# Kernel optimization log

Hardware: AMD Instinct MI355X
Metric: run time of the kernel (lower is better)

The kernel has to match this reference:

```python
import jax, jax.numpy as jnp
from jax import lax
import numpy as np

D_MODEL = 1024
BATCH = 8
SEQ = 2048
DEPTH = 4
DEC_BATCH = 128
DEC_SEQ = 1
PAST_LEN = 16384

D_LRU = D_MODEL // 2
LRU_HEADS = 8
LRU_HD = D_LRU // LRU_HEADS
LRU_C = 8.0
CONV_W = 4
RET_HEADS = 4
RET_DK = D_MODEL // 16
RET_DV = 2 * RET_DK
D_RET = RET_HEADS * RET_DV
ROPE_BASE = 10000.0
SSD_HD = 64
D_SSD = D_MODEL // 2
SSD_HEADS = D_SSD // SSD_HD
SSD_GROUPS = 2
SSD_DSTATE = 128
SSD_CONV_DIM = D_SSD + 2 * SSD_GROUPS * SSD_DSTATE
D_MIX = D_LRU + D_RET + D_SSD
IN_SIZES = (D_LRU, D_LRU, RET_HEADS * RET_DK, RET_HEADS * RET_DK, D_RET, D_RET, D_SSD, SSD_CONV_DIM, SSD_HEADS)
D_IN = 2 * D_LRU + 2 * RET_HEADS * RET_DK + 2 * D_RET + D_SSD + SSD_CONV_DIM + SSD_HEADS
CHUNK = 128
D_FF = 128 * ((8 * D_MODEL // 3 + 127) // 128)
FFN_CONV_W = 3
EPS = 1e-6


def _rmsnorm(x, g):
    xf = x.astype(jnp.float32)
    y = xf * lax.rsqrt(jnp.mean(xf * xf, axis=-1, keepdims=True) + EPS)
    return (y * g.astype(jnp.float32)).astype(x.dtype)


def _split_cols(t, sizes):
    out, start = [], 0
    for s in sizes:
        out.append(t[..., start:start + s])
        start += s
    return out


def _chunk_len(L):
    return CHUNK if L % CHUNK == 0 else L


def _causal_dwconv(x, prev, w, b):
    W = w.shape[0]
    L = x.shape[1]
    xp = jnp.concatenate([prev.astype(x.dtype), x], axis=1)
    y = b
    for k in range(W):
        y = y + w[k] * xp[:, k:k + L]
    return y, xp[:, L:]


def _lin_combine(c1, c2):
    a1, b1 = c1
    a2, b2 = c2
    return a1 * a2, a2 * b1 + b2


def _rg_lru(xc, h0, wr, br, wi, bi, lam):
    f32 = jnp.float32
    bsz, L, _ = xc.shape
    xf = xc.astype(f32)
    xh = xf.reshape(bsz, L, LRU_HEADS, LRU_HD)
    r = jax.nn.sigmoid(jnp.einsum('blhi,hij->blhj', xh, wr.astype(f32)).reshape(bsz, L, D_LRU) + br.astype(f32))
    ig = jax.nn.sigmoid(jnp.einsum('blhi,hij->blhj', xh, wi.astype(f32)).reshape(bsz, L, D_LRU) + bi.astype(f32))
    log_a = -LRU_C * r * jax.nn.softplus(-lam.astype(f32))
    a = jnp.exp(log_a)
    b = jnp.sqrt(-jnp.expm1(2.0 * log_a)) * (ig * xf)
    b = b.at[:, 0].add(a[:, 0] * h0.astype(f32))
    _, h = lax.associative_scan(_lin_combine, (a, b), axis=1)
    return h, h[:, -1]


def _rotary(x, pos):
    half = x.shape[-1] // 2
    freqs = ROPE_BASE ** (-jnp.arange(half, dtype=jnp.float32) / half)
    ang = pos.astype(jnp.float32)[:, None] * freqs[None, :]
    cos = jnp.cos(ang)[None, :, None, :]
    sin = jnp.sin(ang)[None, :, None, :]
    xf = x.astype(jnp.float32)
    x1, x2 = xf[..., :half], xf[..., half:]
    return jnp.concatenate([x1 * cos - x2 * sin, x1 * sin + x2 * cos], axis=-1)


def _retention(q, k, v, s0):
    f32 = jnp.float32
    bsz, L, H, _ = q.shape
    C = _chunk_len(L)
    nc = L // C
    log_g = jnp.log1p(-jnp.exp2(-5.0 - jnp.arange(H, dtype=f32)))
    idx = jnp.arange(C, dtype=f32)
    diff = idx[:, None] - idx[None, :]
    decay = jnp.exp(jnp.where(diff[None] >= 0, diff[None] * log_g[:, None, None], -jnp.inf))
    q_dec = jnp.exp((idx[None, :] + 1.0) * log_g[:, None])[..., None]
    k_dec = jnp.exp((C - 1.0 - idx[None, :]) * log_g[:, None])[..., None]
    c_dec = jnp.exp(C * log_g)[:, None, None]

    def to_chunks(t):
        t = t.astype(f32).reshape(bsz, nc, C, H, t.shape[-1])
        return jnp.moveaxis(t, 1, 0).transpose(0, 1, 3, 2, 4)

    def step(s, inp):
        qb, kb, vb = inp
        scores = jnp.einsum('bhik,bhjk->bhij', qb, kb) * decay
        o = jnp.einsum('bhij,bhjv->bhiv', scores, vb) + jnp.einsum('bhik,bhkv->bhiv', qb * q_dec, s)
        s = s * c_dec + jnp.einsum('bhjk,bhjv->bhkv', kb * k_dec, vb)
        return s, o

    s, o = lax.scan(step, s0.astype(f32), (to_chunks(q), to_chunks(k), to_chunks(v)))
    o = o.transpose(1, 0, 3, 2, 4).reshape(bsz, L, H, v.shape[-1])
    return o, s


def _ssd(x, dt, a, bm, cm, s0):
    f32 = jnp.float32
    bsz, L = x.shape[:2]
    C = _chunk_len(L)
    nc = L // C
    R = SSD_HEADS // SSD_GROUPS
    mv = lambda t: jnp.moveaxis(t, 1, 0)
    xf = mv(x.astype(f32).reshape(bsz, nc, C, SSD_GROUPS, R, SSD_HD))
    dtf = dt.astype(f32).reshape(bsz, nc, C, SSD_GROUPS, R)
    daf = mv(dtf * a.astype(f32).reshape(SSD_GROUPS, R))
    dtf = mv(dtf)
    bf = mv(bm.astype(f32).reshape(bsz, nc, C, SSD_GROUPS, SSD_DSTATE))
    cf = mv(cm.astype(f32).reshape(bsz, nc, C, SSD_GROUPS, SSD_DSTATE))
    causal = jnp.tril(jnp.ones((C, C), dtype=bool))[None, :, :, None, None]

    def step(s, inp):
        xb, dtb, dab, bb, cb = inp
        cum = jnp.cumsum(dab, axis=1)
        seg = cum[:, :, None] - cum[:, None, :]
        lmask = jnp.exp(jnp.where(causal, seg, -jnp.inf))
        cbw = jnp.einsum('bign,bjgn->bijg', cb, bb)
        wgt = cbw[..., None] * lmask * dtb[:, None]
        y = jnp.einsum('bijgr,bjgrp->bigrp', wgt, xb)
        y = y + jnp.einsum('bign,bgrpn->bigrp', cb, s) * jnp.exp(cum)[..., None]
        wlast = jnp.exp(cum[:, -1:] - cum) * dtb
        s = s * jnp.exp(cum[:, -1])[..., None, None] + jnp.einsum('bjgr,bjgrp,bjgn->bgrpn', wlast, xb, bb)
        return s, y

    s0f = s0.astype(f32).reshape(bsz, SSD_GROUPS, R, SSD_HD, SSD_DSTATE)
    s, y = lax.scan(step, s0f, (xf, dtf, daf, bf, cf))
    y = jnp.moveaxis(y, 0, 1).reshape(bsz, L, SSD_HEADS, SSD_HD)
    return y, s.reshape(bsz, SSD_HEADS, SSD_HD, SSD_DSTATE)


def _layer_stack(x, pos, st_lru_conv, st_lru_h, st_ret, st_ssd_conv, st_ssd, st_ffn_conv, w):
    f32 = jnp.float32
    bsz, L, _ = x.shape
    refs = (st_lru_conv, st_lru_h, st_ret, st_ssd_conv, st_ssd, st_ffn_conv)
    new = [[] for _ in refs]
    for l in range(DEPTH):
        h = _rmsnorm(x, w['norm_mix_g'][l])
        proj = jnp.einsum('bld,de->ble', h, w['w_in'][l])
        lru_x, lru_gate, r_q, r_k, r_v, r_g, s_z, s_xbc, s_dt = _split_cols(proj, IN_SIZES)
        xc, lru_buf = _causal_dwconv(lru_x, st_lru_conv[l], w['lru_conv_w'][l], w['lru_conv_b'][l])
        h_lru, lru_last = _rg_lru(xc, st_lru_h[l], w['lru_wr'][l], w['lru_br'][l], w['lru_wi'][l], w['lru_bi'][l], w['lru_lambda'][l])
        y_a = h_lru.astype(x.dtype) * jax.nn.gelu(lru_gate)
        q = _rotary(r_q.reshape(bsz, L, RET_HEADS, RET_DK), pos)
        k = _rotary(r_k.reshape(bsz, L, RET_HEADS, RET_DK), pos) * (RET_DK ** -0.5)
        v = r_v.reshape(bsz, L, RET_HEADS, RET_DV)
        o, ret_last = _retention(q, k, v, st_ret[l])
        o = _rmsnorm(o, w['ret_norm_g'][l]).astype(x.dtype).reshape(bsz, L, D_RET)
        y_b = jax.nn.silu(r_g) * o
        xbc, ssd_buf = _causal_dwconv(s_xbc, st_ssd_conv[l], w['ssd_conv_w'][l], w['ssd_conv_b'][l])
        xbc = jax.nn.silu(xbc)
        xs, bm, cm = _split_cols(xbc, (D_SSD, SSD_GROUPS * SSD_DSTATE, SSD_GROUPS * SSD_DSTATE))
        dt = jax.nn.softplus(s_dt.astype(f32) + w['ssd_dt_bias'][l].astype(f32))
        a = -jnp.exp(w['ssd_a_log'][l].astype(f32))
        ys, ssd_last = _ssd(xs, dt, a, bm.reshape(bsz, L, SSD_GROUPS, SSD_DSTATE), cm.reshape(bsz, L, SSD_GROUPS, SSD_DSTATE), st_ssd[l])
        ys = ys + w['ssd_d'][l].astype(f32)[:, None] * xs.astype(f32).reshape(bsz, L, SSD_HEADS, SSD_HD)
        gated = ys * jax.nn.silu(s_z.astype(f32)).reshape(bsz, L, SSD_HEADS, SSD_HD)
        gated = gated.reshape(bsz, L, SSD_GROUPS, D_SSD // SSD_GROUPS)
        y_c = _rmsnorm(gated, w['ssd_norm_g'][l].reshape(SSD_GROUPS, D_SSD // SSD_GROUPS)).astype(x.dtype).reshape(bsz, L, D_SSD)
        mix = jnp.concatenate([y_a, y_b, y_c], axis=-1)
        x = x + jnp.einsum('blm,md->bld', mix, w['w_out'][l])
        h = _rmsnorm(x, w['norm_ffn_g'][l])
        gu = jnp.einsum('bld,df->blf', h, w['ffn_w_up'][l])
        gate, up = gu[..., :D_FF], gu[..., D_FF:]
        gate, ffn_buf = _causal_dwconv(gate, st_ffn_conv[l], w['ffn_conv_w'][l], w['ffn_conv_b'][l])
        x = x + jnp.einsum('blf,fd->bld', jax.nn.gelu(gate) * up, w['ffn_w_down'][l])
        for lst, val, ref in zip(new, (lru_buf, lru_last, ret_last, ssd_buf, ssd_last, ffn_buf), refs):
            lst.append(val.astype(ref.dtype))
    y = _rmsnorm(x, w['norm_final_g'])
    return y, [jnp.stack(s, axis=0) for s in new]


def setup_inputs(seed: int = 0) -> dict:
    key = jax.random.key(seed)
    ks = iter(jax.random.split(key, 48))
    f32 = jnp.float32

    def nrm(shape, scale):
        return jax.random.normal(next(ks), shape, f32) * scale

    x_prompt = nrm((BATCH, SEQ, D_MODEL), 1.0)
    x_sample = nrm((DEC_BATCH, DEC_SEQ, D_MODEL), 1.0)
    state_lru_conv = nrm((DEPTH, DEC_BATCH, CONV_W - 1, D_LRU), 1.0)
    state_lru_h = nrm((DEPTH, DEC_BATCH, D_LRU), 0.5)
    state_ret = nrm((DEPTH, DEC_BATCH, RET_HEADS, RET_DK, RET_DV), 0.5)
# ... rest of the reference not shown
```

## Files before the change

### kernel.hip

```cpp
#include <hip/hip_runtime.h>
#include <hip/hip_cooperative_groups.h>
#include <cstdio>
namespace cg = cooperative_groups;

#define LAS __attribute__((address_space(3)))
typedef unsigned short bf16_t;
typedef short bf16x8 __attribute__((ext_vector_type(8)));
typedef short s16x4 __attribute__((ext_vector_type(4)));
typedef float f32x4 __attribute__((ext_vector_type(4)));
typedef float f32x2 __attribute__((ext_vector_type(2)));
typedef unsigned u32x4 __attribute__((ext_vector_type(4)));
typedef unsigned u32x2 __attribute__((ext_vector_type(2)));

constexpr int DM = 1024, NB = 8, SEQ = 2048, DEPTH = 4, NS = 128;
constexpr int TP = NB * SEQ;
constexpr int TT = TP + NS;
constexpr int DLRU = 512, DIN = 4104, NPROJ = 4096, DMIX = 1536, DFF = 2816, DGU = 5632;
constexpr int NCH = 32;
constexpr float EPS = 1e-6f;
constexpr int PC_LX = 0, PC_LG = 512, PC_Q = 1024, PC_K = 1280, PC_V = 1536, PC_RG = 2048, PC_Z = 2560, PC_XBC = 3072;

constexpr size_t O_Y = 0;
constexpr size_t O_LCP = (size_t)TT * DM;
constexpr size_t O_LCS = O_LCP + (size_t)DEPTH * NB * 3 * 512;
// ... 321 lines not shown
#pragma unroll
            for (int bj = 0; bj < 2; ++bj)
#pragma unroll
                for (int m = 0; m < 4; ++m)
#pragma unroll
                    for (int n = 0; n < 2; ++n) s += acc[ai][bj][m][n][0] + acc[ai][bj][m][n][1] + acc[ai][bj][m][n][2] + acc[ai][bj][m][n][3];
        if (s != s) C[0] = s;
    }
};
}

template <int K, int MODE  >
__device__ __forceinline__ void thin_gemm(LAS unsigned char* lds, const bf16_t* A, const bf16_t* Bt, int N, void* out, int ldc, bf16_t* xb, u64* rss) {
    const int tid = TIDX, wid = tid >> 6, lane = tid & 63, fr = lane & 15, fq = lane >> 4;
    constexpr int KW = K / 8, STEPS = KW / 32;
    const int ntask = (N / 16) * 8;
    LAS f32x4* red = (LAS f32x4*)lds;
    const int per = (ntask + (int)gridDim.x - 1) / (int)gridDim.x, t0 = blockIdx.x * per, t1 = min(ntask, t0 + per);
    for (int base = t0; base < t1; base += 8) {
        const int nr = min(8, t1 - base);
#pragma unroll (STEPS <= 4 ? 4 : 2)
        for (int i = 0; i < nr; ++i) {
            const int t = base + i, ct = t >> 3, rt = t & 7;
            const bf16_t* ap = A + (size_t)(rt * 16 + fr) * K + wid * KW + 8 * fq;
            const bf16_t* bp = Bt + (size_t)(ct * 16 + fr) * K + wid * KW + 8 * fq;
            bf16x8 a[STEPS], b[STEPS];
#pragma unroll
            for (int s = 0; s < STEPS; ++s) { a[s] = *(const bf16x8*)(ap + 32 * s); b[s] = *(const bf16x8*)(bp + 32 * s); }
            f32x4 acc = {0.f, 0.f, 0.f, 0.f};
#pragma unroll
            for (int s = 0; s < STEPS; ++s) acc = MFMA(b[s], a[s], acc);
            red[(i * 8 + wid) * 64 + lane] = acc;
        }
        __syncthreads();
        if (wid < nr) {
            const int t = base + wid, ct = t >> 3, rt = t & 7;
            f32x4 s = red[(wid * 8) * 64 + lane];
#pragma unroll
            for (int w = 1; w < 8; ++w) s = s + red[(wid * 8 + w) * 64 + lane];
            const int row = rt * 16 + fr, col = ct * 16 + 4 * fq;
            if (MODE == 0) { const float rs = rstd_fix(rss[row]);
                u32x2 w2; w2.x = pk2(s[0] * rs, s[1] * rs); w2.y = pk2(s[2] * rs, s[3] * rs); *(u32x2*)((bf16_t*)out + (size_t)row * ldc + col) = w2; }
            else { u32x2* pp = (u32x2*)(xb + (size_t)row * ldc + col); float o[4]; unpack4(*pp, o);
                u32x2 w2; w2.x = pk2(o[0] + s[0], o[1] + s[1]); w2.y = pk2(o[2] + s[2], o[3] + s[3]); *pp = w2;
                unpack4(w2, o);
                float ss = o[0] * o[0] + o[1] * o[1] + o[2] * o[2] + o[3] * o[3];
                ss += shfl_xor_(ss, 16, lane); ss += shfl_xor_(ss, 32, lane);
                if (fq == 0) atomicAdd(rss + row, ss_fix(ss)); }
        }
        __syncthreads();
    }
}

__device__ __forceinline__ void thin_gemm_act(LAS unsigned char* lds, const bf16_t* A, const bf16_t* Bt, const u64* rss, const float* cw, const float* cb, const float* st, float* fo, bf16_t* act, int c0, int cnt) {
    const int tid = TIDX, wid = tid >> 6, lane = tid & 63, fr = lane & 15, fq = lane >> 4;
    constexpr int K = DM, KW = K / 8, STEPS = KW / 32;
    const int ntask = (DFF / 16) * 8;
    LAS f32x4* red = (LAS f32x4*)lds;
    if ((int)blockIdx.x < c0) return;
    const int per = (ntask + cnt - 1) / cnt, t0 = ((int)blockIdx.x - c0) * per, t1 = min(ntask, t0 + per);
    for (int base = t0; base < t1; base += 8) {
        const int nr = min(8, t1 - base);
#pragma unroll 2
        for (int i = 0; i < nr; ++i) {
            const int t = base + i, ft = t >> 3, rt = t & 7;
            const int f = ft * 16 + fr, wrow = 256 * (f >> 7) + (f & 127);
            const bf16_t* ap = A + (size_t)(rt * 16 + fr) * K + wid * KW + 8 * fq;
            const bf16_t* bg = Bt + (size_t)wrow * K + wid * KW + 8 * fq;
            const bf16_t* bu = bg + (size_t)128 * K;
            bf16x8 a[STEPS], b1[STEPS], b2[STEPS];
#pragma unroll
            for (int s = 0; s < STEPS; ++s) { a[s] = *(const bf16x8*)(ap + 32 * s); b1[s] = *(const bf16x8*)(bg + 32 * s); b2[s] = *(const bf16x8*)(bu + 32 * s); }
            f32x4 ag = {0.f, 0.f, 0.f, 0.f}, au = {0.f, 0.f, 0.f, 0.f};
#pragma unroll
            for (int s = 0; s < STEPS; ++s) { ag = MFMA(b1[s], a[s], ag); au = MFMA(b2[s], a[s], au); }
            red[(i * 8 + wid) * 64 + lane] = ag; red[4096 + (i * 8 + wid) * 64 + lane] = au;
        }
        __syncthreads();
        if (wid < nr) {
            const int t = base + wid, ft = t >> 3, rt = t & 7;
            f32x4 g = red[(wid * 8) * 64 + lane], up = red[4096 + (wid * 8) * 64 + lane];
#pragma unroll
            for (int w = 1; w < 8; ++w) { g = g + red[(wid * 8 + w) * 64 + lane]; up = up + red[4096 + (wid * 8 + w) * 64 + lane]; }
            const int s = rt * 16 + fr, f = ft * 16 + 4 * fq;
            const float rs = rstd_fix(rss[s]);
            g = g * rs; up = up * rs;
            const f32x4 p0 = *(const f32x4*)(st + ((size_t)s * 2 + 0) * DFF + f), p1 = *(const f32x4*)(st + ((size_t)s * 2 + 1) * DFF + f);
            const f32x4 c0 = *(const f32x4*)(cw + f), c1 = *(const f32x4*)(cw + DFF + f), c2 = *(const f32x4*)(cw + 2 * DFF + f), cbv = *(const f32x4*)(cb + f);
            float o[4];
#pragma unroll
            for (int e = 0; e < 4; ++e) o[e] = geluf_(cbv[e] + c0[e] * p0[e] + c1[e] * p1[e] + c2[e] * g[e]) * up[e];
            u32x2 w2; w2.x = pk2(o[0], o[1]); w2.y = pk2(o[2], o[3]); *(u32x2*)(act + (size_t)s * DFF + f) = w2;
            *(f32x4*)(fo + ((size_t)s * 2 + 0) * DFF + f) = p1; *(f32x4*)(fo + ((size_t)s * 2 + 1) * DFF + f) = g;
        }
        __syncthreads();
    }
}
__device__ __forceinline__ void act_fixup(const Params& p, int l, int pm) {
    const bf16_t* gs01 = (const bf16_t*)(p.ws + W_GS01); const bf16_t* us01 = (const bf16_t*)(p.ws + W_US01); const bf16_t* gs23 = (const bf16_t*)(p.ws + W_GS23);
    bf16_t* act = (bf16_t*)(p.ws + W_DS);
    const float* cw = p.in[27] + (size_t)l * 3 * DFF; const float* cb = p.in[28] + (size_t)l * DFF;
    const int tid = TIDX;
    constexpr int NU = 8 * (DFF / 8), NK = (NU + 511) / 512;
    u32x4 rg[NK], ru[NK], r1[NK], r2[NK];
#pragma unroll
    for (int k = 0; k < NK; ++k) {
        const int idx = tid + 512 * k;
        rg[k] = ru[k] = r1[k] = r2[k] = (u32x4){0u, 0u, 0u, 0u};
        if (idx < NU) {
            const int rsel = idx / (DFF / 8), c0 = (idx % (DFF / 8)) * 8, blk = pm * 4 + (rsel >> 1), rr = rsel & 1;
            const bool seq0 = (blk & 31) == 0;
            rg[k] = *(const u32x4*)(gs01 + ((size_t)blk * 2 + rr) * DFF + c0);
            ru[k] = *(const u32x4*)(us01 + ((size_t)blk * 2 + rr) * DFF + c0);
            if (rr == 0) { if (!seq0) { r1[k] = *(const u32x4*)(gs23 + ((size_t)(blk - 1) * 2 + 1) * DFF + c0); r2[k] = *(const u32x4*)(gs23 + ((size_t)(blk - 1) * 2 + 0) * DFF + c0); } }
            else { r1[k] = *(const u32x4*)(gs01 + ((size_t)blk * 2 + 0) * DFF + c0); if (!seq0) r2[k] = *(const u32x4*)(gs23 + ((size_t)(blk - 1) * 2 + 1) * DFF + c0); }
        }
    }
#pragma unroll
    for (int k = 0; k < NK; ++k) {
        const int idx = tid + 512 * k;
        if (idx < NU) {
            const int rsel = idx / (DFF / 8), c0 = (idx % (DFF / 8)) * 8, blk = pm * 4 + (rsel >> 1), rr = rsel & 1;
            float g[8], up[8], g1[8], g2[8], o[8];
            unpack8(rg[k], g); unpack8(ru[k], up); unpack8(r1[k], g1); unpack8(r2[k], g2);
#pragma unroll
            for (int e = 0; e < 8; ++e) o[e] = geluf_(cb[c0 + e] + cw[c0 + e] * g2[e] + cw[DFF + c0 + e] * g1[e] + cw[2 * DFF + c0 + e] * g[e]) * up[e];
            *(u32x4*)(act + ((size_t)blk * 64 + rr) * DFF + c0) = pack8(o);
        }
    }
}

constexpr int TILES_L = 3520;
constexpr int SLACK_TILES = 12;
template <class MAP>
__device__ __forceinline__ void convert_tiles(const Params& p, LAS unsigned char* lds, int first_grp, int ngrp, int stride, MAP&& map) {
    const int tid = TIDX;
    LAS float* tl = (LAS float*)lds;
    for (int grp = first_grp; grp < ngrp; grp += stride) {
        const float* src[4]; bf16_t* dst[4]; int Ks[4], ldns[4]; const float* gs[4];
        f32x4 v[4][2];
#pragma unroll
        for (int q = 0; q < 4; ++q) {
            const int idx = map(grp * 4 + q);
            const int l = idx / TILES_L; int r = idx % TILES_L;
            int kt, nt;
            if (r < 1024) { gs[q] = p.in[8] + l * DM; src[q] = p.in[9] + (size_t)l * DM * DIN; ldns[q] = DIN; Ks[q] = DM; dst[q] = (bf16_t*)(p.ws + W_WIN) + (size_t)l * NPROJ * DM; nt = r % 64; kt = r / 64; }
            else if (r < 1408) { r -= 1024; gs[q] = nullptr; src[q] = p.in[24] + (size_t)l * DMIX * DM; ldns[q] = DM; Ks[q] = DMIX; dst[q] = (bf16_t*)(p.ws + W_WOUT) + (size_t)l * DM * DMIX; nt = r % 16; kt = r / 16; }
            else if (r < 2816) { r -= 1408; gs[q] = p.in[25] + l * DM; src[q] = p.in[26] + (size_t)l * DM * DGU; ldns[q] = DGU; Ks[q] = DM; dst[q] = (bf16_t*)(p.ws + W_WUP) + (size_t)l * DGU * DM; nt = r % 88; kt = r / 88; }
            else { r -= 2816; gs[q] = nullptr; src[q] = p.in[29] + (size_t)l * DFF * DM; ldns[q] = DM; Ks[q] = DFF; dst[q] = (bf16_t*)(p.ws + W_WDOWN) + (size_t)l * DM * DFF; nt = r % 16; kt = r / 16; }
            int drow = nt * 64;
            if (ldns[q] == DGU) { const int f = drow < DFF ? drow : drow - DFF; drow = 256 * (f >> 7) + (f & 127) + (drow < DFF ? 0 : 128); }
            src[q] += (size_t)(kt * 64) * ldns[q] + nt * 64; dst[q] += (size_t)drow * Ks[q] + kt * 64;
#pragma unroll
            for (int ps = 0; ps < 2; ++ps) { v[q][ps] = *(const f32x4*)(src[q] + (size_t)((tid >> 4) + ps * 32) * ldns[q] + (tid & 15) * 4); if (gs[q]) v[q][ps] = v[q][ps] * gs[q][kt * 64 + (tid >> 4) + ps * 32]; }
        }
#pragma unroll
        for (int q = 0; q < 4; ++q)
#pragma unroll
            for (int ps = 0; ps < 2; ++ps) { LAS float* t = tl + q * 4160 + ((tid >> 4) + ps * 32) * 65 + (tid & 15) * 4; t[0] = v[q][ps][0]; t[1] = v[q][ps][1]; t[2] = v[q][ps][2]; t[3] = v[q][ps][3]; }
        __syncthreads();
#pragma unroll
        for (int q = 0; q < 4; ++q) {
            const int n = tid >> 3, kq = tid & 7;
            float f[8];
#pragma unroll
            for (int e = 0; e < 8; ++e) f[e] = tl[q * 4160 + (8 * kq + e) * 65 + n];
            *(u32x4*)(dst[q] + (size_t)n * Ks[q] + 8 * kq) = pack8(f);
        }
        __syncthreads();
    }
}
__device__ __forceinline__ int slack_r0() { return gridDim.x == 256 ? 128 * SLACK_TILES : 0; }

__device__ void phase_prep(const Params& p, LAS unsigned char* lds) {
    const int tid = TIDX;
    {
        const int r0 = slack_r0(), span = TILES_L - r0, n = TILES_L + (DEPTH - 1) * span;
        convert_tiles(p, lds, blockIdx.x, n / 4, gridDim.x, [=](int j) { if (j < TILES_L) return j; const int jj = j - TILES_L; return (1 + jj / span) * TILES_L + r0 + jj % span; });
    }
    const int gt = blockIdx.x * 512 + tid, gn = gridDim.x * 512;
    {
        bf16_t* wrT = (bf16_t*)(p.ws + W_LRUW); bf16_t* wiT = wrT + DEPTH * 8 * 64 * 64;
        for (int i = gt; i < DEPTH * 8 * 64 * 64; i += gn) {
            const int lh = i >> 12, j = (i >> 6) & 63, ii = i & 63;
            wrT[i] = f2bf(p.in[12][(size_t)lh * 4096 + ii * 64 + j]);
            wiT[i] = f2bf(p.in[14][(size_t)lh * 4096 + ii * 64 + j]);
        }
    }
    {
        float* rc = (float*)(p.ws + W_ROPE); float* rs = rc + 2049 * 32;
        for (int i = gt; i < 2049 * 32; i += gn) {
            const int pos = (i >> 5) < 2048 ? (i >> 5) : 16384; const int d = i & 31;
            const float freq = powf(10000.f, -(float)d / 32.f);
            const float ang = (float)pos * freq;
            rc[i] = cosf(ang); rs[i] = sinf(ang);
        }
    }
    {
        bf16_t* wdt = (bf16_t*)(p.ws + W_WDT);
        for (int i = gt; i < DEPTH * 16 * DM; i += gn) {
            const int l = i >> 14, j = (i >> 10) & 15, k = i & 1023;
            wdt[i] = j < 8 ? f2bf(p.in[8][l * DM + k] * p.in[9][((size_t)l * DM + k) * DIN + NPROJ + j]) : (bf16_t)0;
        }
    }
    {
        u64* rss = (u64*)(p.ws + W_RSS);
        for (int i = gt; i < 8 * TT; i += gn) rss[TT + i] = 0ull;
    }
    {
        const int wid = tid >> 6, lane = tid & 63;
        bf16_t* xb = (bf16_t*)(p.ws + W_XB); u64* rss = (u64*)(p.ws + W_RSS);
        const int nw = gridDim.x * 8;
        for (int row0 = blockIdx.x * 8 + wid; row0 < TT; row0 += 4 * nw) {
            f32x4 v[4][4];
#pragma unroll
            for (int r = 0; r < 4; ++r) { const int row = row0 + r * nw; const float* src = row < TP ? p.in[0] + (size_t)row * DM : p.in[1] + (size_t)(row - TP) * DM;
#pragma unroll
                for (int i = 0; i < 4; ++i) v[r][i] = row < TT ? *(const f32x4*)(src + i * 256 + lane * 4) : (f32x4){0.f, 0.f, 0.f, 0.f}; }
#pragma unroll
            for (int r = 0; r < 4; ++r) { const int row = row0 + r * nw; float ss = 0.f;
                if (row < TT) {
#pragma unroll
                    for (int i = 0; i < 4; ++i) { u32x2 w; w.x = pk2(v[r][i][0], v[r][i][1]); w.y = pk2(v[r][i][2], v[r][i][3]); *(u32x2*)(xb + (size_t)row * DM + i * 256 + lane * 4) = w;
                        float o[4]; unpack4(w, o); ss += o[0] * o[0] + o[1] * o[1] + o[2] * o[2] + o[3] * o[3]; }
                }
                ss = wave_sum(ss, lane);
                if (lane == 0 && row < TT) rss[row] = ss_fix(ss);
            }
        }
    }
}

__device__ void phase_dt(const Params& p, int l) {
    const int tid = TIDX, wid = tid >> 6, lane = tid & 63, fr = lane & 15, fq = lane >> 4;
    const bf16_t* xb = (const bf16_t*)(p.ws + W_XB); const bf16_t* wdt = (const bf16_t*)(p.ws + W_WDT) + (size_t)l * 16 * DM;
    const u64* rss = (const u64*)(p.ws + W_RSS) + (size_t)(2 * l) * TT; float* dtraw = (float*)(p.ws + W_DT);
    for (int tile = blockIdx.x * 8 + wid; tile < TT / 16; tile += gridDim.x * 8) {
        const bf16_t* ap = xb + (size_t)(tile * 16 + fr) * DM + 8 * fq; const bf16_t* bp = wdt + (size_t)fr * DM + 8 * fq;
        f32x4 acc = {0.f, 0.f, 0.f, 0.f};
#pragma unroll 16
        for (int s = 0; s < 32; ++s) acc = MFMA(*(const bf16x8*)(bp + 32 * s), *(const bf16x8*)(ap + 32 * s), acc);
        const int row = tile * 16 + fr;
        if (fq < 2) { const float rs = rstd_fix(rss[row]); *(f32x4*)(dtraw + (size_t)row * 8 + 4 * fq) = acc * rs; }
    }
}

__device__ void phase_final(const Params& p) {
    const int tid = TIDX, wid = tid >> 6, lane = tid & 63;
    const bf16_t* xb = (const bf16_t*)(p.ws + W_XB);
    const float* g = p.in[30];
    f32x4 g4[4];
#pragma unroll
    for (int i = 0; i < 4; ++i) g4[i] = *(const f32x4*)(g + i * 256 + lane * 4);
    const int nw = gridDim.x * 8;
    for (int row0 = blockIdx.x * 8 + wid; row0 < TT; row0 += 4 * nw) {
        u32x2 raw[4][4];
#pragma unroll
        for (int r = 0; r < 4; ++r) { const int row = row0 + r * nw;
#pragma unroll
            for (int i = 0; i < 4; ++i) raw[r][i] = row < TT ? *(const u32x2*)(xb + (size_t)row * DM + i * 256 + lane * 4) : (u32x2){0u, 0u}; }
#pragma unroll
        for (int r = 0; r < 4; ++r) { const int row = row0 + r * nw;
            f32x4 v[4]; float ss = 0.f;
#pragma unroll
            for (int i = 0; i < 4; ++i) { float o[4]; unpack4(raw[r][i], o); v[i] = (f32x4){o[0], o[1], o[2], o[3]}; ss += o[0] * o[0] + o[1] * o[1] + o[2] * o[2] + o[3] * o[3]; }
            ss = wave_sum(ss, lane);
            const float rstd = rsqrtf(ss * (1.f / DM) + EPS);
            if (row < TT) {
#pragma unroll
                for (int i = 0; i < 4; ++i) *(f32x4*)(p.out + (size_t)row * DM + i * 256 + lane * 4) = v[i] * rstd * g4[i];
            }
        }
    }
}


__device__ __forceinline__ float ret_logg(int h) { return log1pf(-exp2f(-5.f - (float)h)); }

template <class CM, class F>
__device__ __forceinline__ void conv64(const bf16_t* proj, int row0, int tseq0, int pc0, const float* cw, const float* cb, int C, int nchunks, CM&& chmap, F&& emit) {
    for (int u = TIDX; u < nchunks * 8; u += 512) {
        const int q = u % nchunks, seg = u / nchunks, c = chmap(q), j0 = seg * 8;
        const bf16_t* src = proj + (size_t)(row0 + j0) * NPROJ + pc0 + c;
        u32x4 raw[11];
        if (tseq0 + j0 == 0) { raw[0] = (u32x4){0u, 0u, 0u, 0u}; raw[1] = raw[0]; raw[2] = raw[0]; }
        else { raw[0] = *(const u32x4*)(src - 3 * NPROJ); raw[1] = *(const u32x4*)(src - 2 * NPROJ); raw[2] = *(const u32x4*)(src - NPROJ); }
#pragma unroll
        for (int j = 0; j < 8; ++j) raw[3 + j] = *(const u32x4*)(src + (size_t)j * NPROJ);
        float w0[8], w1[8], w2[8], w3[8], bb[8];
#pragma unroll
        for (int e = 0; e < 8; ++e) { w0[e] = cw[c + e]; w1[e] = cw[C + c + e]; w2[e] = cw[2 * C + c + e]; w3[e] = cw[3 * C + c + e]; bb[e] = cb[c + e]; }
        float h3[8], h2[8], h1[8];
        unpack8(raw[0], h3); unpack8(raw[1], h2); unpack8(raw[2], h1);
#pragma unroll
        for (int j = 0; j < 8; ++j) {
            float cur[8], y[8];
            unpack8(raw[3 + j], cur);
#pragma unroll
            for (int e = 0; e < 8; ++e) y[e] = bb[e] + w0[e] * h3[e] + w1[e] * h2[e] + w2[e] * h1[e] + w3[e] * cur[e];
            emit(j0 + j, q, c, y);
#pragma unroll
            for (int e = 0; e < 8; ++e) { h3[e] = h2[e]; h2[e] = h1[e]; h1[e] = cur[e]; }
        }
    }
}

__device__ __forceinline__ void rot16(const bf16_t* src, const float* rc, const float* rs, float scale, LAS bf16_t* dst) {
    float x1[16], x2[16], o1[16], o2[16];
    unpack8(*(const u32x4*)src, x1); unpack8(*(const u32x4*)(src + 8), x1 + 8);
    unpack8(*(const u32x4*)(src + 32), x2); unpack8(*(const u32x4*)(src + 40), x2 + 8);
#pragma unroll
    for (int e = 0; e < 16; ++e) { const float c = rc[e], s = rs[e]; o1[e] = (x1[e] * c - x2[e] * s) * scale; o2[e] = (x1[e] * s + x2[e] * c) * scale; }
    *(LAS u32x4*)dst = pack8(o1); *(LAS u32x4*)(dst + 8) = pack8(o1 + 8);
    *(LAS u32x4*)(dst + 32) = pack8(o2); *(LAS u32x4*)(dst + 40) = pack8(o2 + 8);
}

__device__ void ret_m1(const Params& p, LAS unsigned char* lds, int b, int c) {
    const int tid = TIDX, wid = tid >> 6, lane = tid & 63, fr = lane & 15, fq = lane >> 4;
    const bf16_t* proj = (const bf16_t*)(p.ws + W_PROJ);
    const float* rc = (const float*)(p.ws + W_ROPE); const float* rs = rc + 2049 * 32;
    float* dS = (float*)(p.ws + W_DS);
    LAS bf16_t* Kt = (LAS bf16_t*)lds;
    LAS bf16_t* Vt = (LAS bf16_t*)(lds + 33792);
// ... 393 lines not shown
#pragma unroll
            for (int kk = 0; kk < 2; ++kk) a1 = MFMA(frag_tr(X, 72, kk * 32, pt * 16, fr, fq), Yp[kk], a1);
#pragma unroll
            for (int kk = 0; kk < 4; ++kk) a2 = MFMA(frag_row(S, 136, pt * 16, kk * 32, fr, fq), Yc[kk], a2);
            const int pp = pt * 16 + 4 * fq;
            float xv[4], zv[4]; unpack4(*(const LAS u32x2*)(X + irow * 72 + pp), xv);
            unpack4(zraw[pt], zv);
            f32x4 r;
#pragma unroll
            for (int i = 0; i < 4; ++i) { const float y = a1[i] + ecum * a2[i] + Dh * xv[i]; r[i] = y * siluf_(zv[i]); ssq += r[i] * r[i]; }
            gy[pr][pt] = r;
        }
        __syncthreads();
    }
    f32x4 ngv[2][4];
#pragma unroll
    for (int pr = 0; pr < 2; ++pr)
#pragma unroll
        for (int pt = 0; pt < 4; ++pt) ngv[pr][pt] = *(const f32x4*)(p.in[23] + l * 512 + g * 256 + (2 * pr + hh) * 64 + pt * 16 + 4 * fq);
    ssq += shfl_xor_(ssq, 16, lane); ssq += shfl_xor_(ssq, 32, lane);
    if (fq == 0) ssqb[irow * 2 + hh] = ssq;
    __syncthreads();
    const float rstd = rsqrtf((ssqb[irow * 2] + ssqb[irow * 2 + 1]) * (1.f / 256.f) + EPS);
#pragma unroll
    for (int pr = 0; pr < 2; ++pr)
#pragma unroll
        for (int pt = 0; pt < 4; ++pt) {
            const int chn = g * 256 + (2 * pr + hh) * 64 + pt * 16 + 4 * fq;
            const f32x4 ng = ngv[pr][pt];
            u32x2 w; w.x = pk2(gy[pr][pt][0] * rstd * ng[0], gy[pr][pt][1] * rstd * ng[1]); w.y = pk2(gy[pr][pt][2] * rstd * ng[2], gy[pr][pt][3] * rstd * ng[3]);
            *(u32x2*)(mix + t * DMIX + 1024 + chn) = w;
        }
    __syncthreads();
}

__device__ void sample_item(const Params& p, LAS unsigned char* lds, int l, int s, int g) {
    const int tid = TIDX, wid = tid >> 6, lane = tid & 63;
    const bf16_t* proj = (const bf16_t*)(p.ws + W_PROJ);
    bf16_t* mix = (bf16_t*)(p.ws + W_HB);
    const size_t t = TP + s;
    const bf16_t* prow = proj + t * NPROJ;
    LAS float* sv = (LAS float*)lds;
    LAS float* sdt = sv + 512;
    LAS float* gy = sv + 520;
    LAS float* sq = sv + 776;
    LAS float* ro = sv + 1032;
    LAS float* sxc = sv + 2304;
    f32x4 ssd0[4][4], ret0[2][4];
    {
        const int n4 = (tid & 31) * 4, pr = tid >> 5;
#pragma unroll
        for (int hl = 0; hl < 4; ++hl)
#pragma unroll
            for (int ps = 0; ps < 4; ++ps) ssd0[hl][ps] = *(const f32x4*)(p.in[6] + ((size_t)(l * NS + s) * 8 + 4 * g + hl) * 8192 + (ps * 16 + pr) * 128 + n4);
#pragma unroll
        for (int hh = 0; hh < 2; ++hh)
#pragma unroll
            for (int ps = 0; ps < 4; ++ps) ret0[hh][ps] = *(const f32x4*)(p.in[4] + ((size_t)(l * NS + s) * 4 + 2 * g + hh) * 8192 + (ps * 16 + pr) * 128 + n4);
    }
    {
        const int ch = tid < 256 ? g * 256 + tid : (tid < 384 ? 512 + g * 128 + (tid - 256) : 768 + g * 128 + (tid - 384));
        const float* cw = p.in[18] + (size_t)l * 4 * 1024; const float* st = p.in[5] + (size_t)(l * NS + s) * 3 * 1024;
        const float cur = bf2f(prow[PC_XBC + ch]);
        const float s0 = st[ch], s1 = st[1024 + ch], s2 = st[2048 + ch];
        const float y = p.in[19][l * 1024 + ch] + cw[ch] * s0 + cw[1024 + ch] * s1 + cw[2048 + ch] * s2 + cw[3072 + ch] * cur;
        sv[tid] = siluf_(y);
        float* so = p.out + O_SCS + (size_t)(l * NS + s) * 3 * 1024;
        so[ch] = s1; so[1024 + ch] = s2; so[2048 + ch] = cur;
        if (tid < 4) {
            const int h = 4 * g + tid;
            const float dt = softplusf_(((const float*)(p.ws + W_DT))[t * 8 + h] + p.in[20][l * 8 + h]);
            sdt[tid] = dt; sdt[4 + tid] = fexp_(-dt * fexp_(p.in[21][l * 8 + h]));
        }
    }
    __syncthreads();
    {
        const int n4 = (tid & 31) * 4, pr = tid >> 5;
        const f32x4 bv = *(const LAS f32x4*)(sv + 256 + n4), cv = *(const LAS f32x4*)(sv + 384 + n4);
        float part[4][4]; bf16_t zr[4][4];
#pragma unroll
        for (int hl = 0; hl < 4; ++hl)
#pragma unroll
            for (int ps = 0; ps < 4; ++ps) zr[hl][ps] = prow[PC_Z + (4 * g + hl) * 64 + ps * 16 + pr];
#pragma unroll
        for (int hl = 0; hl < 4; ++hl) {
            const int h = 4 * g + hl;
            const float dt = sdt[hl], eda = sdt[4 + hl];
            float* S1 = p.out + O_SS + ((size_t)(l * NS + s) * 8 + h) * 8192;
#pragma unroll
            for (int ps = 0; ps < 4; ++ps) {
                const int pp = ps * 16 + pr;
                const float xp = sv[hl * 64 + pp];
                const f32x4 sn = ssd0[hl][ps] * eda + bv * (dt * xp);
                *(f32x4*)(S1 + pp * 128 + n4) = sn;
                part[hl][ps] = cv[0] * sn[0] + cv[1] * sn[1] + cv[2] * sn[2] + cv[3] * sn[3];
            }
        }
#pragma unroll
        for (int o = 16; o >= 1; o >>= 1)
#pragma unroll
            for (int hl = 0; hl < 4; ++hl)
#pragma unroll
                for (int ps = 0; ps < 4; ++ps) part[hl][ps] += shfl_xor_(part[hl][ps], o, lane);
        if ((tid & 31) == 0) {
#pragma unroll
            for (int hl = 0; hl < 4; ++hl)
#pragma unroll
                for (int ps = 0; ps < 4; ++ps) { const int pp = ps * 16 + pr; const float y = part[hl][ps] + p.in[22][l * 8 + 4 * g + hl] * sv[hl * 64 + pp]; gy[hl * 64 + pp] = y * siluf_(bf2f(zr[hl][ps])); }
        }
    }
    __syncthreads();
    {
        const f32x4 v = *(const LAS f32x4*)(gy + lane * 4);
        const float ssq = wave_sum(v[0] * v[0] + v[1] * v[1] + v[2] * v[2] + v[3] * v[3], lane);
        const float rstd = rsqrtf(ssq * (1.f / 256.f) + EPS);
        if (tid < 256) mix[t * DMIX + 1024 + g * 256 + tid] = f2bf(gy[tid] * rstd * p.in[23][l * 512 + g * 256 + tid]);
    }
    if (tid < 128) {
        const int hh = tid >> 6, w = (tid >> 5) & 1, d = tid & 31, h = 2 * g + hh;
        const int col = (w ? PC_K : PC_Q) + h * 64;
        const float x1 = bf2f(prow[col + d]), x2 = bf2f(prow[col + 32 + d]);
        const float* rc = (const float*)(p.ws + W_ROPE); const float* rs = rc + 2049 * 32;
        const float cs = rc[2048 * 32 + d], sn = rs[2048 * 32 + d], sc = w ? 0.125f : 1.f;
        sq[w * 128 + hh * 64 + d] = (x1 * cs - x2 * sn) * sc; sq[w * 128 + hh * 64 + 32 + d] = (x1 * sn + x2 * cs) * sc;
    }
    __syncthreads();
#pragma unroll
    for (int hh = 0; hh < 2; ++hh) {
        const int h = 2 * g + hh;
        const float gh = 1.f - exp2f(-5.f - (float)h);
        const int v4 = (tid & 31) * 4, kr = tid >> 5;
        float vv[4]; unpack4(*(const u32x2*)(prow + PC_V + h * 128 + v4), vv);
        const float* S0 = p.in[4] + ((size_t)(l * NS + s) * 4 + h) * 8192; float* S1 = p.out + O_RS + ((size_t)(l * NS + s) * 4 + h) * 8192;
        f32x4 part = {0.f, 0.f, 0.f, 0.f};
#pragma unroll
        for (int ps = 0; ps < 4; ++ps) {
            const int k = ps * 16 + kr;
            const float kk = sq[128 + hh * 64 + k], qq = sq[hh * 64 + k];
            const f32x4 s0 = ret0[hh][ps];
            f32x4 sn; sn[0] = gh * s0[0] + kk * vv[0]; sn[1] = gh * s0[1] + kk * vv[1]; sn[2] = gh * s0[2] + kk * vv[2]; sn[3] = gh * s0[3] + kk * vv[3];
            *(f32x4*)(S1 + k * 128 + v4) = sn;
            part = part + sn * qq;
        }
#pragma unroll
        for (int i = 0; i < 4; ++i) part[i] += shfl_xor_(part[i], 32, lane);
        if (lane < 32) *(LAS f32x4*)(ro + wid * 128 + v4) = part;
        __syncthreads();
        if (tid < 128) {
            float o = 0.f;
#pragma unroll
            for (int w = 0; w < 8; ++w) o += ro[w * 128 + tid];
            float ssq = wave_sum(o * o, lane);
            ro[1024 + tid] = o; if (lane == 0) ro[1152 + wid] = ssq;
        }
        __syncthreads();
        if (tid < 128) {
            const float rstd = rsqrtf((ro[1152] + ro[1153]) * (1.f / 128.f) + EPS);
            const float o = ro[1024 + tid];
            mix[t * DMIX + 512 + h * 128 + tid] = f2bf(siluf_(bf2f(prow[PC_RG + h * 128 + tid])) * (o * rstd * p.in[17][l * 512 + h * 128 + tid]));
        }
        __syncthreads();
    }
    if (tid < 256) {
        const int ch = 256 * g + tid;
        const float* cw = p.in[10] + (size_t)l * 4 * 512; const float* st = p.in[2] + (size_t)(l * NS + s) * 3 * 512;
        const float cur = bf2f(prow[PC_LX + ch]);
        const float s0 = st[ch], s1 = st[512 + ch], s2 = st[1024 + ch];
        sxc[tid] = p.in[11][l * 512 + ch] + cw[ch] * s0 + cw[512 + ch] * s1 + cw[1024 + ch] * s2 + cw[1536 + ch] * cur;
        float* so = p.out + O_LCS + (size_t)(l * NS + s) * 3 * 512;
        so[ch] = s1; so[512 + ch] = s2; so[1024 + ch] = cur;
    }
    __syncthreads();
    if (tid < 256) {
        const int j = tid & 63, hl = tid >> 6, h = 4 * g + hl, ch = h * 64 + j;
        const float* wr = p.in[12] + (size_t)(l * 8 + h) * 4096; const float* wi = p.in[14] + (size_t)(l * 8 + h) * 4096;
        float r = 0.f, ig = 0.f;
        for (int i = 0; i < 64; ++i) { const float xv = sxc[hl * 64 + i]; r += xv * wr[i * 64 + j]; ig += xv * wi[i * 64 + j]; }
        r = sigmoidf_(r + p.in[13][l * 512 + ch]); ig = sigmoidf_(ig + p.in[15][l * 512 + ch]);
        const float sp = log1pf(fexp_(-p.in[16][l * 512 + ch]));
        const float la = -8.f * r * sp, a = fexp_(la);
        const float hn = a * p.in[3][(size_t)(l * NS + s) * 512 + ch] + __builtin_amdgcn_sqrtf(fmaxf(-expm1f(2.f * la), 0.f)) * ig * sxc[tid];
        p.out[O_LHS + (size_t)(l * NS + s) * 512 + ch] = hn;
        mix[t * DMIX + ch] = f2bf(hn * geluf_(bf2f(prow[PC_LG + ch])));
    }
    __syncthreads();
}

#ifndef ITMASK
#define ITMASK 0xFF
#endif
#define IT_EN(x) (((ITMASK) >> (x)) & 1)
#ifndef REP_ITEM
#define REP_ITEM 0
#endif
// ... 66 lines not shown
            const unsigned og = xb_add(&bar[XB_TOP], 1u);
            const unsigned tg = og / nx;
            if (og + 1u == (tg + 1u) * nx) xb_add(&bar[XB_TOPGEN], 1u);
            else XB_SPIN(xb_ld(&bar[XB_TOPGEN]) == tg, bar);
            __builtin_amdgcn_fence(__ATOMIC_ACQUIRE, "agent");
            xb_add(&bar[XB_XGEN(b.x)], 1u);
            asm volatile("s_waitcnt vmcnt(0)" ::: "memory");
        } else {
            XB_SPIN(xb_ld(&bar[XB_XGEN(b.x)]) == gen, bar);
            __builtin_amdgcn_fence(__ATOMIC_ACQUIRE, "agent");
            asm volatile("s_waitcnt vmcnt(0)" ::: "memory");
        }
    }
    __syncthreads();
}

constexpr int NPHASE = 2 + 7 * DEPTH;
#ifndef PHMASK
#define PHMASK 0xFFF
#endif
#define PH_EN(x) (((PHMASK) >> (x)) & 1)
__device__ __forceinline__ void run_phase(const Params& p, LAS unsigned char* lds, int ph) {
    if (ph == 0) { if (PH_EN(10)) phase_prep(p, lds); return; }
    if (ph == NPHASE - 1) { if (PH_EN(11)) phase_final(p); return; }
    const int l = (ph - 1) / 7, s = (ph - 1) % 7;
    bf16_t* mix = (bf16_t*)(p.ws + W_HB); bf16_t* xb = (bf16_t*)(p.ws + W_XB); bf16_t* big = (bf16_t*)(p.ws + W_PROJ); bf16_t* act = (bf16_t*)(p.ws + W_DS);
    u64* rss = (u64*)(p.ws + W_RSS);
    pg8::StaticOrder S;
    switch (s) {
    case 0: if (PH_EN(1)) {
        const bf16_t* W = (const bf16_t*)(p.ws + W_WIN) + (size_t)l * NPROJ * DM;
        const u64* r = rss + (size_t)(2 * l) * TT;
        S.init(TP, NPROJ, gridDim.x, blockIdx.x);
        pg8::gemm_phase(lds, pg8::Gemm{xb, W, TP, NPROJ, DM}, S, pg8::EpiBf16{big, NPROJ, r});
        phase_dt(p, l);
        thin_gemm<DM, 0>(lds, xb + (size_t)TP * DM, W, NPROJ, big + (size_t)TP * NPROJ, NPROJ, nullptr, (u64*)r + TP);
    } break;
    case 1: if (PH_EN(2)) phase_m1(p, lds, l); break;
    case 2: if (PH_EN(3)) phase_m15(p, l); break;
    case 3: if (PH_EN(4)) phase_m2(p, lds, l); break;
    case 4: if (PH_EN(5)) {
        const bf16_t* W = (const bf16_t*)(p.ws + W_WOUT) + (size_t)l * DM * DMIX;
        u64* r = rss + (size_t)(2 * l + 1) * TT;
        S.init(TP, DM, gridDim.x, blockIdx.x);
        pg8::gemm_phase(lds, pg8::Gemm{mix, W, TP, DM, DMIX}, S, pg8::EpiResid{DM, xb, r});
        thin_gemm<DMIX, 1>(lds, mix + (size_t)TP * DMIX, W, DM, nullptr, DM, xb + (size_t)TP * DM, r + TP);
    } break;
    case 5: if (PH_EN(7)) {
        const bf16_t* W = (const bf16_t*)(p.ws + W_WUP) + (size_t)l * DGU * DM;
        const u64* r = rss + (size_t)(2 * l + 1) * TT;
        const float* cw = p.in[27] + (size_t)l * 3 * DFF; const float* cb = p.in[28] + (size_t)l * DFF;
        S.init(TP, DGU, gridDim.x, blockIdx.x);
        pg8::gemm_phase(lds, pg8::Gemm{xb, W, TP, DGU, DM}, S, pg8::EpiAct{act, r, cw, cb, (bf16_t*)(p.ws + W_GS01), (bf16_t*)(p.ws + W_US01), (bf16_t*)(p.ws + W_GS23), p.out + O_FCP + (size_t)l * NB * 2 * DFF});
        const bool split = gridDim.x == 256;
        if (split && l + 1 < DEPTH && blockIdx.x >= 128) {
            const int base = (l + 1) * TILES_L + ((int)blockIdx.x - 128) * SLACK_TILES;
            convert_tiles(p, lds, 0, SLACK_TILES / 4, 1, [=](int j) { return base + j; });
        }
        thin_gemm_act(lds, xb + (size_t)TP * DM, W, r + TP, cw, cb, p.in[7] + (size_t)l * NS * 2 * DFF, p.out + O_FCS + (size_t)l * NS * 2 * DFF, act + (size_t)TP * DFF, split ? 128 : 0, split ? 128 : (int)gridDim.x);
    } break;
    case 6: if (PH_EN(9)) {
        const bf16_t* W = (const bf16_t*)(p.ws + W_WDOWN) + (size_t)l * DM * DFF;
        u64* r = rss + (size_t)(2 * l + 2) * TT;
        S.init(TP, DM, gridDim.x, blockIdx.x);
        { pg8::Unit uu; for (int i = 0; S.next(i, uu); ++i) act_fixup(p, l, uu.pm); __threadfence(); __syncthreads(); }
        pg8::gemm_phase(lds, pg8::Gemm{act, W, TP, DM, DFF}, S, pg8::EpiResid{DM, xb, r});
        thin_gemm<DFF, 1>(lds, act + (size_t)TP * DFF, W, DM, nullptr, DM, xb + (size_t)TP * DM, r + TP);
    } break;
    }
}

__global__ void __launch_bounds__(512, 2) mega(Params p, int ph0, int ph1, int coop) {
    extern __shared__ __attribute__((aligned(16))) unsigned char shm[];
    LAS unsigned char* lds = (LAS unsigned char*)shm;
    cg::grid_group grid = cg::this_grid();
    volatile LAS unsigned* st = (volatile LAS unsigned*)(lds + LDS_BYTES);
    if (threadIdx.x < 4) st[threadIdx.x] = 0u;
    __syncthreads();
    XcdBarrier xb = xcd_barrier_post((unsigned*)(p.ws + W_BAR), st);
    for (int ph = ph0; ph < ph1; ++ph) {
        int reps = 1;
#ifdef REP_MASK
        { const int s = (ph == 0) ? 10 : (ph == NPHASE - 1 ? 11 : (ph - 1) % 7); if ((REP_MASK >> s) & 1) reps = 2; }
#endif
        for (int r = 0; r < reps; ++r) { run_phase(p, lds, ph); if (reps > 1) __syncthreads(); }
        if (coop && ph + 1 < ph1) {
            if (coop == 2) grid.sync();
            xcd_barrier(xb);
#ifdef REP_SYNC
            xcd_barrier(xb);
#endif
        }
    }
}

extern "C" void kernel_launch(void* const* d_in, const int* in_sizes, int n_in, void* d_out, int out_size, void* d_ws, size_t ws_size, hipStream_t stream) {
    static int grid_blocks = 0;
    if (!grid_blocks) {
        int dev = 0, cus = 0, per_cu = 0;
        hipGetDevice(&dev);
        hipDeviceGetAttribute(&cus, hipDeviceAttributeMultiprocessorCount, dev);
        hipFuncSetAttribute((const void*)mega, hipFuncAttributeMaxDynamicSharedMemorySize, LDS_BYTES + 16);
        hipOccupancyMaxActiveBlocksPerMultiprocessor(&per_cu, (const void*)mega, 512, LDS_BYTES + 16);
        if (per_cu < 1) per_cu = 1;
        grid_blocks = cus * per_cu;
        if (grid_blocks > 256) grid_blocks = 256;
        if (ws_size < W_END) fprintf(stderr, "kernel_launch: workspace too small: %zu < %zu\n", ws_size, (size_t)W_END);
    }
    Params p{};
    for (int i = 0; i < 31; ++i) p.in[i] = (const float*)d_in[i];
    p.out = (float*)d_out; p.ws = (unsigned char*)d_ws;
    hipMemsetAsync((unsigned char*)d_ws + W_BAR, 0, XCD_BAR_WORDS * 4, stream);
// ... 6 lines not shown
```

Before: 3.663 ms.

## Drop slack-block weight conversion overlap and use nontemporal loads/stores for streaming data

Removes the scheme where, during the FFN up-projection phase, half the blocks converted the next layer's weight tiles to bf16 while the other half ran the sample-token thin GEMM. All weight conversion now happens up front in the prep phase, and the thin GEMM spreads across the whole grid again. Streaming reads and writes of inputs, final outputs and the recurrent states also become nontemporal loads and stores, to avoid polluting the caches. The trade is that the overlap between conversion and layer compute is lost, and the prep phase grows longer.

Result: no change. 3.605 ms (-1.6%).

```diff
diff --git a/kernel.hip b/kernel.hip
--- a/kernel.hip
+++ b/kernel.hip
@@ -397,13 +397,12 @@
     }
 }
 
-__device__ __forceinline__ void thin_gemm_act(LAS unsigned char* lds, const bf16_t* A, const bf16_t* Bt, const u64* rss, const float* cw, const float* cb, const float* st, float* fo, bf16_t* act, int c0, int cnt) {
+__device__ __forceinline__ void thin_gemm_act(LAS unsigned char* lds, const bf16_t* A, const bf16_t* Bt, const u64* rss, const float* cw, const float* cb, const float* st, float* fo, bf16_t* act) {
     const int tid = TIDX, wid = tid >> 6, lane = tid & 63, fr = lane & 15, fq = lane >> 4;
     constexpr int K = DM, KW = K / 8, STEPS = KW / 32;
     const int ntask = (DFF / 16) * 8;
     LAS f32x4* red = (LAS f32x4*)lds;
-    if ((int)blockIdx.x < c0) return;
-    const int per = (ntask + cnt - 1) / cnt, t0 = ((int)blockIdx.x - c0) * per, t1 = min(ntask, t0 + per);
+    const int per = (ntask + (int)gridDim.x - 1) / (int)gridDim.x, t0 = blockIdx.x * per, t1 = min(ntask, t0 + per);
     for (int base = t0; base < t1; base += 8) {
         const int nr = min(8, t1 - base);
 #pragma unroll 2
@@ -475,19 +474,16 @@
     }
 }
 
-constexpr int TILES_L = 3520;
-constexpr int SLACK_TILES = 12;
-template <class MAP>
-__device__ __forceinline__ void convert_tiles(const Params& p, LAS unsigned char* lds, int first_grp, int ngrp, int stride, MAP&& map) {
+__device__ void phase_prep(const Params& p, LAS unsigned char* lds) {
     const int tid = TIDX;
     LAS float* tl = (LAS float*)lds;
-    for (int grp = first_grp; grp < ngrp; grp += stride) {
+    for (int grp = blockIdx.x; grp < DEPTH * 3520 / 4; grp += gridDim.x) {
         const float* src[4]; bf16_t* dst[4]; int Ks[4], ldns[4]; const float* gs[4];
         f32x4 v[4][2];
 #pragma unroll
         for (int q = 0; q < 4; ++q) {
-            const int idx = map(grp * 4 + q);
-            const int l = idx / TILES_L; int r = idx % TILES_L;
+            const int idx = grp * 4 + q;
+            const int l = idx / 3520; int r = idx % 3520;
             int kt, nt;
             if (r < 1024) { gs[q] = p.in[8] + l * DM; src[q] = p.in[9] + (size_t)l * DM * DIN; ldns[q] = DIN; Ks[q] = DM; dst[q] = (bf16_t*)(p.ws + W_WIN) + (size_t)l * NPROJ * DM; nt = r % 64; kt = r / 64; }
             else if (r < 1408) { r -= 1024; gs[q] = nullptr; src[q] = p.in[24] + (size_t)l * DMIX * DM; ldns[q] = DM; Ks[q] = DMIX; dst[q] = (bf16_t*)(p.ws + W_WOUT) + (size_t)l * DM * DMIX; nt = r % 16; kt = r / 16; }
@@ -497,7 +493,7 @@
             if (ldns[q] == DGU) { const int f = drow < DFF ? drow : drow - DFF; drow = 256 * (f >> 7) + (f & 127) + (drow < DFF ? 0 : 128); }
             src[q] += (size_t)(kt * 64) * ldns[q] + nt * 64; dst[q] += (size_t)drow * Ks[q] + kt * 64;
 #pragma unroll
-            for (int ps = 0; ps < 2; ++ps) { v[q][ps] = *(const f32x4*)(src[q] + (size_t)((tid >> 4) + ps * 32) * ldns[q] + (tid & 15) * 4); if (gs[q]) v[q][ps] = v[q][ps] * gs[q][kt * 64 + (tid >> 4) + ps * 32]; }
+            for (int ps = 0; ps < 2; ++ps) { v[q][ps] = __builtin_nontemporal_load((const f32x4*)(src[q] + (size_t)((tid >> 4) + ps * 32) * ldns[q] + (tid & 15) * 4)); if (gs[q]) v[q][ps] = v[q][ps] * gs[q][kt * 64 + (tid >> 4) + ps * 32]; }
         }
 #pragma unroll
         for (int q = 0; q < 4; ++q)
@@ -513,15 +509,6 @@
             *(u32x4*)(dst[q] + (size_t)n * Ks[q] + 8 * kq) = pack8(f);
         }
         __syncthreads();
-    }
-}
-__device__ __forceinline__ int slack_r0() { return gridDim.x == 256 ? 128 * SLACK_TILES : 0; }
-
-__device__ void phase_prep(const Params& p, LAS unsigned char* lds) {
-    const int tid = TIDX;
-    {
-        const int r0 = slack_r0(), span = TILES_L - r0, n = TILES_L + (DEPTH - 1) * span;
-        convert_tiles(p, lds, blockIdx.x, n / 4, gridDim.x, [=](int j) { if (j < TILES_L) return j; const int jj = j - TILES_L; return (1 + jj / span) * TILES_L + r0 + jj % span; });
     }
     const int gt = blockIdx.x * 512 + tid, gn = gridDim.x * 512;
     {
@@ -561,7 +548,7 @@
 #pragma unroll
             for (int r = 0; r < 4; ++r) { const int row = row0 + r * nw; const float* src = row < TP ? p.in[0] + (size_t)row * DM : p.in[1] + (size_t)(row - TP) * DM;
 #pragma unroll
-                for (int i = 0; i < 4; ++i) v[r][i] = row < TT ? *(const f32x4*)(src + i * 256 + lane * 4) : (f32x4){0.f, 0.f, 0.f, 0.f}; }
+                for (int i = 0; i < 4; ++i) v[r][i] = row < TT ? __builtin_nontemporal_load((const f32x4*)(src + i * 256 + lane * 4)) : (f32x4){0.f, 0.f, 0.f, 0.f}; }
 #pragma unroll
             for (int r = 0; r < 4; ++r) { const int row = row0 + r * nw; float ss = 0.f;
                 if (row < TT) {
@@ -613,7 +600,7 @@
             const float rstd = rsqrtf(ss * (1.f / DM) + EPS);
             if (row < TT) {
 #pragma unroll
-                for (int i = 0; i < 4; ++i) *(f32x4*)(p.out + (size_t)row * DM + i * 256 + lane * 4) = v[i] * rstd * g4[i];
+                for (int i = 0; i < 4; ++i) __builtin_nontemporal_store(v[i] * rstd * g4[i], (f32x4*)(p.out + (size_t)row * DM + i * 256 + lane * 4));
             }
         }
     }
@@ -1113,11 +1100,11 @@
 #pragma unroll
         for (int hl = 0; hl < 4; ++hl)
 #pragma unroll
-            for (int ps = 0; ps < 4; ++ps) ssd0[hl][ps] = *(const f32x4*)(p.in[6] + ((size_t)(l * NS + s) * 8 + 4 * g + hl) * 8192 + (ps * 16 + pr) * 128 + n4);
+            for (int ps = 0; ps < 4; ++ps) ssd0[hl][ps] = __builtin_nontemporal_load((const f32x4*)(p.in[6] + ((size_t)(l * NS + s) * 8 + 4 * g + hl) * 8192 + (ps * 16 + pr) * 128 + n4));
 #pragma unroll
         for (int hh = 0; hh < 2; ++hh)
 #pragma unroll
-            for (int ps = 0; ps < 4; ++ps) ret0[hh][ps] = *(const f32x4*)(p.in[4] + ((size_t)(l * NS + s) * 4 + 2 * g + hh) * 8192 + (ps * 16 + pr) * 128 + n4);
+            for (int ps = 0; ps < 4; ++ps) ret0[hh][ps] = __builtin_nontemporal_load((const f32x4*)(p.in[4] + ((size_t)(l * NS + s) * 4 + 2 * g + hh) * 8192 + (ps * 16 + pr) * 128 + n4));
     }
     {
         const int ch = tid < 256 ? g * 256 + tid : (tid < 384 ? 512 + g * 128 + (tid - 256) : 768 + g * 128 + (tid - 384));
@@ -1153,7 +1140,7 @@
                 const int pp = ps * 16 + pr;
                 const float xp = sv[hl * 64 + pp];
                 const f32x4 sn = ssd0[hl][ps] * eda + bv * (dt * xp);
-                *(f32x4*)(S1 + pp * 128 + n4) = sn;
+                __builtin_nontemporal_store(sn, (f32x4*)(S1 + pp * 128 + n4));
                 part[hl][ps] = cv[0] * sn[0] + cv[1] * sn[1] + cv[2] * sn[2] + cv[3] * sn[3];
             }
         }
@@ -1200,7 +1187,7 @@
             const float kk = sq[128 + hh * 64 + k], qq = sq[hh * 64 + k];
             const f32x4 s0 = ret0[hh][ps];
             f32x4 sn; sn[0] = gh * s0[0] + kk * vv[0]; sn[1] = gh * s0[1] + kk * vv[1]; sn[2] = gh * s0[2] + kk * vv[2]; sn[3] = gh * s0[3] + kk * vv[3];
-            *(f32x4*)(S1 + k * 128 + v4) = sn;
+            __builtin_nontemporal_store(sn, (f32x4*)(S1 + k * 128 + v4));
             part = part + sn * qq;
         }
 #pragma unroll
@@ -1373,12 +1360,7 @@
         const float* cw = p.in[27] + (size_t)l * 3 * DFF; const float* cb = p.in[28] + (size_t)l * DFF;
         S.init(TP, DGU, gridDim.x, blockIdx.x);
         pg8::gemm_phase(lds, pg8::Gemm{xb, W, TP, DGU, DM}, S, pg8::EpiAct{act, r, cw, cb, (bf16_t*)(p.ws + W_GS01), (bf16_t*)(p.ws + W_US01), (bf16_t*)(p.ws + W_GS23), p.out + O_FCP + (size_t)l * NB * 2 * DFF});
-        const bool split = gridDim.x == 256;
-        if (split && l + 1 < DEPTH && blockIdx.x >= 128) {
-            const int base = (l + 1) * TILES_L + ((int)blockIdx.x - 128) * SLACK_TILES;
-            convert_tiles(p, lds, 0, SLACK_TILES / 4, 1, [=](int j) { return base + j; });
-        }
-        thin_gemm_act(lds, xb + (size_t)TP * DM, W, r + TP, cw, cb, p.in[7] + (size_t)l * NS * 2 * DFF, p.out + O_FCS + (size_t)l * NS * 2 * DFF, act + (size_t)TP * DFF, split ? 128 : 0, split ? 128 : (int)gridDim.x);
+        thin_gemm_act(lds, xb + (size_t)TP * DM, W, r + TP, cw, cb, p.in[7] + (size_t)l * NS * 2 * DFF, p.out + O_FCS + (size_t)l * NS * 2 * DFF, act + (size_t)TP * DFF);
     } break;
     case 6: if (PH_EN(9)) {
         const bf16_t* W = (const bf16_t*)(p.ws + W_WDOWN) + (size_t)l * DM * DFF;
```
